# Optimization experiments

Measured on AMD Instinct MI355X. Metric: run time of the kernel, lower is better.

## Reference

```python
import math
import jax, jax.numpy as jnp
from jax import lax

D_MODEL = 1024
BATCH = 8
SEQ = 2048
DEPTH = 2
DEC_BATCH = 128
DEC_SEQ = 8
PAST_LEN = 16384

N_EVEN = (DEPTH + 1) // 2
N_ODD = DEPTH // 2

H_RET = 4
DK_RET = 128
DV_RET = 128
ROPE_BASE = 10000.0
H_HG = 4
DK_HG = 128
DV_HG = 128
IN_EVEN = 2 * H_RET * DK_RET + 2 * H_RET * DV_RET + 2 * H_HG * DK_HG + 2 * H_HG * DV_HG
MIX_EVEN = H_RET * DV_RET + H_HG * DV_HG
H_SSD = 16
P_SSD = 64
N_SSD = 128
G_SSD = 2
D_INNER = H_SSD * P_SSD
CONV_W = 4
CONV_DIM = D_INNER + 2 * G_SSD * N_SSD
S5_GS = 16
S5_WIDTH = D_MODEL // 2
S5_G = S5_WIDTH // S5_GS
S5_P = 64
IN_ODD = D_INNER + CONV_DIM + H_SSD + S5_WIDTH
MIX_ODD = D_INNER + S5_WIDTH
D_FF = 4 * D_MODEL
CHUNK = 128
CHUNK_VEC = 64
EPS = 1e-6


def _rmsnorm(x, w):
    xf = x.astype(jnp.float32)
    y = xf * lax.rsqrt(jnp.mean(xf * xf, axis=-1, keepdims=True) + EPS)
    return (y * w.astype(jnp.float32)).astype(x.dtype)


def _split(x, sizes):
    out, start = [], 0
    for s in sizes:
        out.append(x[..., start:start + s])
        start += s
    return out


def _rope(x, pos):
    half = x.shape[-1] // 2
    inv_freq = ROPE_BASE ** (-jnp.arange(half, dtype=jnp.float32) / half)
    ang = pos[:, None] * inv_freq[None, :]
    cos = jnp.cos(ang)[None, :, None, :]
    sin = jnp.sin(ang)[None, :, None, :]
    x1, x2 = x[..., :half], x[..., half:]
    return jnp.concatenate([x1 * cos - x2 * sin, x1 * sin + x2 * cos], axis=-1)


def _pick_chunk(t, c):
    return c if t % c == 0 else t


def _to_chunks(a, c):
    b, t = a.shape[:2]
    return jnp.moveaxis(a.reshape((b, t // c, c) + a.shape[2:]), 1, 0)


def _from_chunks(a):
    n, b, c = a.shape[:3]
    return jnp.moveaxis(a, 0, 1).reshape((b, n * c) + a.shape[3:])


def _scalar_decay_recurrence(q, k, v, log_a, s0, chunk):
    c = _pick_chunk(q.shape[1], chunk)
    causal = jnp.tril(jnp.ones((c, c), dtype=bool))

    def step(s, blk):
        qc, kc, vc, lc = blk
        cum = jnp.cumsum(lc, axis=1)
        diff = cum[:, :, None, :] - cum[:, None, :, :]
        decay = jnp.exp(jnp.where(causal[None, :, :, None], diff, -jnp.inf))
        scores = jnp.einsum('bthn,bshn->btsh', qc, kc) * decay
        o = (jnp.einsum('btsh,bshp->bthp', scores, vc)
             + jnp.einsum('bthn,bhnp->bthp', qc, s) * jnp.exp(cum)[..., None])
        to_end = jnp.exp(cum[:, -1:, :] - cum)
        s_new = (s * jnp.exp(cum[:, -1, :])[:, :, None, None]
                 + jnp.einsum('bshn,bshp->bhnp', kc * to_end[..., None], vc))
        return s_new, o

    blocks = (_to_chunks(q, c), _to_chunks(k, c), _to_chunks(v, c), _to_chunks(log_a, c))
    s_t, o = lax.scan(step, s0, blocks)
    return _from_chunks(o), s_t


def _vector_decay_recurrence(q, k, v, log_f, s0, chunk):
    c = _pick_chunk(q.shape[1], chunk)
    causal = jnp.tril(jnp.ones((c, c), dtype=bool))

    def step(s, blk):
        qc, kc, vc, lc = blk
        cum = jnp.cumsum(lc, axis=1)
        diff = cum[:, :, None] - cum[:, None]
        decay = jnp.exp(jnp.where(causal[None, :, :, None, None], diff, -jnp.inf))
        scores = jnp.einsum('btshk,bshk->btsh', qc[:, :, None] * decay, kc)
        o = (jnp.einsum('btsh,bshv->bthv', scores, vc)
             + jnp.einsum('bthk,bhkv->bthv', qc * jnp.exp(cum), s))
        s_new = (s * jnp.exp(cum[:, -1])[..., None]
                 + jnp.einsum('bshk,bshv->bhkv', kc * jnp.exp(cum[:, -1:] - cum), vc))
        return s_new, o

    blocks = (_to_chunks(q, c), _to_chunks(k, c), _to_chunks(v, c), _to_chunks(log_f, c))
    s_t, o = lax.scan(step, s0, blocks)
    return _from_chunks(o), s_t


def _linear_combine(e1, e2):
    a1, b1 = e1
    a2, b2 = e2
    return a1 * a2, a2 * b1 + b2


def _s5(u, h0_re, h0_im, lam_re, lam_im, log_step, b_re, b_im, c_re, c_im, d):
    f32 = jnp.float32
    lam = lax.complex(lam_re.astype(f32), lam_im.astype(f32))
    dt = jnp.exp(log_step.astype(f32))[:, None]
    lam_bar = jnp.exp(lam * dt)
    b_bar = ((lam_bar - 1.0) / lam)[..., None] * lax.complex(b_re.astype(f32), b_im.astype(f32))
    bu = jnp.einsum('btgc,gpc->btgp', u.astype(jnp.complex64), b_bar)
    h0 = lax.complex(h0_re.astype(f32), h0_im.astype(f32))
    bu = bu.at[:, 0].add(lam_bar * h0)
    a = jnp.broadcast_to(lam_bar, bu.shape)
    _, hs = lax.associative_scan(_linear_combine, (a, bu), axis=1)
    c = lax.complex(c_re.astype(f32), c_im.astype(f32))
    y = jnp.einsum('btgp,gcp->btgc', hs, c).real + d.astype(f32).reshape(S5_G, S5_GS) * u
    h_last = hs[:, -1]
    return y, h_last.real, h_last.imag


def _even_mixer(h, pos, s_ret, s_hg, w_in, w_out, ret_norm_w, hg_norm_w, lb):
    f32 = jnp.float32
    bsz, t, _ = h.shape
    proj = jnp.einsum('btd,de->bte', h, w_in)
    q_r, k_r, v_r, g_r, q_h, f_h, i_h, g_h = _split(
        proj, [H_RET * DK_RET] * 2 + [H_RET * DV_RET] * 2 + [H_HG * DK_HG] * 2 + [H_HG * DV_HG] * 2)
    q_r = _rope(q_r.astype(f32).reshape(bsz, t, H_RET, DK_RET), pos)
    k_r = _rope(k_r.astype(f32).reshape(bsz, t, H_RET, DK_RET), pos) * (DK_RET ** -0.5)
    v_r = v_r.astype(f32).reshape(bsz, t, H_RET, DV_RET)
    log_gamma = jnp.log1p(-jnp.exp2(-5.0 - jnp.arange(H_RET, dtype=f32)))
    o_r, s_ret_new = _scalar_decay_recurrence(
        q_r, k_r, v_r, jnp.broadcast_to(log_gamma, (bsz, t, H_RET)), s_ret.astype(f32), CHUNK)
    mu = jnp.mean(o_r, axis=-1, keepdims=True)
    var = jnp.mean(jnp.square(o_r - mu), axis=-1, keepdims=True)
    o_r = (o_r - mu) * lax.rsqrt(var + EPS) * ret_norm_w.astype(f32)
    o_r = o_r.reshape(bsz, t, H_RET * DV_RET) * jax.nn.silu(g_r.astype(f32))
    f = lb + (1.0 - lb) * jax.nn.sigmoid(f_h.astype(f32))
    f = f.reshape(bsz, t, H_HG, DK_HG)
    q_h = q_h.astype(f32).reshape(bsz, t, H_HG, DK_HG)
    i_h = i_h.astype(f32).reshape(bsz, t, H_HG, DV_HG)
    o_h, s_hg_new = _vector_decay_recurrence(q_h, 1.0 - f, i_h, jnp.log(f), s_hg.astype(f32), CHUNK_VEC)
    o_h = o_h * lax.rsqrt(jnp.mean(o_h * o_h, axis=-1, keepdims=True) + EPS) * hg_norm_w.astype(f32)
    o_h = o_h.reshape(bsz, t, H_HG * DV_HG) * jax.nn.silu(g_h.astype(f32))
    mix = jnp.concatenate([o_r, o_h], axis=-1).astype(h.dtype)
    out = jnp.einsum('bte,ed->btd', mix, w_out)
    return out, s_ret_new.astype(s_ret.dtype), s_hg_new.astype(s_hg.dtype)


def _odd_mixer(h, s_ssm, s_conv, s_re, s_im, w_in, w_out, conv_w, conv_b, dt_bias, a_log, d_ssm,
               ssm_norm_w, lam_re, lam_im, log_step, b_re, b_im, c_re, c_im, s5_d, w_glu, b_glu):
    f32 = jnp.float32
    bsz, t, _ = h.shape
    proj = jnp.einsum('btd,de->bte', h, w_in)
    z, xbc, dt, u = _split(proj, [D_INNER, CONV_DIM, H_SSD, S5_WIDTH])
    xbc_in = jnp.concatenate([s_conv.astype(f32), xbc.astype(f32)], axis=1)
    conv = lax.conv_general_dilated(
        xbc_in, conv_w.astype(f32)[:, None, :], window_strides=(1,), padding='VALID',
        dimension_numbers=('NWC', 'WIO', 'NWC'), feature_group_count=CONV_DIM)
    conv_new = xbc_in[:, -(CONV_W - 1):]
    xbc = jax.nn.silu(conv + conv_b.astype(f32))
    xs, bm, cm = _split(xbc, [D_INNER, G_SSD * N_SSD, G_SSD * N_SSD])
    xs = xs.reshape(bsz, t, H_SSD, P_SSD)
    bm = jnp.repeat(bm.reshape(bsz, t, G_SSD, N_SSD), H_SSD // G_SSD, axis=2)
    cm = jnp.repeat(cm.reshape(bsz, t, G_SSD, N_SSD), H_SSD // G_SSD, axis=2)
    dt = jax.nn.softplus(dt.astype(f32) + dt_bias.astype(f32))
    a = -jnp.exp(a_log.astype(f32))
    y, s_ssm_new = _scalar_decay_recurrence(cm, bm, xs * dt[..., None], dt * a, s_ssm.astype(f32), CHUNK)
    y = y + d_ssm.astype(f32)[:, None] * xs
    y = y.reshape(bsz, t, D_INNER) * jax.nn.silu(z.astype(f32))
    yg = y.reshape(bsz, t, G_SSD, D_INNER // G_SSD)
    yg = yg * lax.rsqrt(jnp.mean(yg * yg, axis=-1, keepdims=True) + EPS)
    y = yg.reshape(bsz, t, D_INNER) * ssm_norm_w.astype(f32)
    yd, re_new, im_new = _s5(u.astype(f32).reshape(bsz, t, S5_G, S5_GS), s_re, s_im, lam_re, lam_im,
                             log_step, b_re, b_im, c_re, c_im, s5_d)
    g = jax.nn.gelu(yd.reshape(bsz, t, S5_WIDTH))
    yd = g * jax.nn.sigmoid(jnp.einsum('bte,ef->btf', g, w_glu.astype(f32)) + b_glu.astype(f32))
    mix = jnp.concatenate([y, yd], axis=-1).astype(h.dtype)
    out = jnp.einsum('bte,ed->btd', mix, w_out)
    return (out, s_ssm_new.astype(s_ssm.dtype), conv_new.astype(s_conv.dtype),
            re_new.astype(s_re.dtype), im_new.astype(s_im.dtype))


def _ffn(h, w_up, w_down):
    return jnp.einsum('btf,fd->btd', jnp.square(jax.nn.relu(jnp.einsum('btd,df->btf', h, w_up))), w_down)


def _forward(x, pos_offset, s_ret, s_hg, s_ssm, s_conv, s_re, s_im, p):
    t = x.shape[1]
    pos = jnp.arange(pos_offset, pos_offset + t, dtype=jnp.float32)
    lb_all = jnp.cumsum(jax.nn.softmax(p['hgrn_lower_bounds'].astype(jnp.float32), axis=0), axis=0)
    ret_l, hg_l, ssm_l, conv_l, re_l, im_l = [], [], [], [], [], []
    h = x
    for layer in range(DEPTH):
        i = layer // 2
        hn = _rmsnorm(h, p['norm_mix_pre'][layer])
        if layer % 2 == 0:
            mix, sr, sh = _even_mixer(hn, pos, s_ret[i], s_hg[i], p['w_in_even'][i], p['w_out_even'][i],
                                      p['ret_norm_w'][i], p['hgrn_norm_w'][i], lb_all[i])
            ret_l.append(sr)
            hg_l.append(sh)
# ... rest of the reference not shown
```

## Files before the change

### kernel.hip

```cpp
#include <hip/hip_runtime.h>
#include <hip/hip_cooperative_groups.h>
#include <cstdio>
namespace cg = cooperative_groups;

typedef unsigned short bf16_t;
typedef short bf16x8 __attribute__((ext_vector_type(8)));
typedef float f32x4 __attribute__((ext_vector_type(4)));
typedef unsigned u32x4 __attribute__((ext_vector_type(4)));

#define NTHR 512
#ifndef REPS
#define REPS 1
#endif
#ifndef REPO
#define REPO 1
#endif
#ifndef REPC
#define REPC 1
#endif
#ifndef REPR
#define REPR 1
#endif
#ifndef REPG
#define REPG 1
#endif
#define HALF_LDS 73728
#ifndef REP0
#define REP0 1
#endif
#ifndef REPS
#define REPS 1
#endif
#ifndef REPO
#define REPO 1
#endif
#ifndef REPC
#define REPC 1
#endif
#ifndef REPY
#define REPY 21
#endif
#define ROWS 17408
#define EPSV 1e-6f
#define TIDX(w) ((w) * 64 + (int)__builtin_amdgcn_mbcnt_hi(~0u, __builtin_amdgcn_mbcnt_lo(~0u, 0u)))

constexpr size_t W_IN = 0;
constexpr size_t W_OUT0 = 8388608;
constexpr size_t W_GLU = 6815744;
constexpr size_t W_OUT1 = 7340032;
constexpr size_t W_UP = 10485760;
constexpr size_t W_DOWN = 18874368;
constexpr size_t OFF_A = 29360128;
constexpr size_t OFF_GBUF = OFF_A + 111411200;
constexpr size_t OFF_ST = OFF_A + 142606336;
constexpr size_t OFF_H = OFF_ST + 67108864;
constexpr size_t OFF_SM = OFF_H + 53477376;
constexpr size_t OFF_ROPE = OFF_SM;
constexpr size_t OFF_ROWSS = OFF_SM + 1052672;
constexpr size_t OFF_SSDST = OFF_SM + 1331200;
constexpr size_t OFF_DTBUF = OFF_SM + 1470464;
constexpr size_t OFF_LB = OFF_SM + 2584576;
constexpr size_t OFF_S5TAB = OFF_SM + 2586624;
constexpr size_t OFF_S5E = OFF_SM + 2897920;
constexpr size_t OFF_S5H = OFF_SM + 9189376;
constexpr size_t OFF_BAR = OFF_SM + 15480832;

constexpr size_t O_RET = 17825792, O_HG = 26738688, O_SSM = 35651584, O_CONV = 53477376, O_S5RE = 54104064, O_S5IM = 54382592;

struct Params {
  const float *x_prompt, *x_sample, *state_ret, *state_hgrn, *state_ssm, *state_conv, *state_s5_re, *state_s5_im;
  const float *norm_mix_pre, *norm_mix_post, *norm_ffn_pre, *norm_ffn_post;
  const float *w_in_even, *w_out_even, *ret_norm_w, *hgrn_lb, *hgrn_norm_w, *w_in_odd, *conv_w, *conv_b, *dt_bias, *a_log, *d_ssm, *ssm_norm_w;
  const float *s5_lam_re, *s5_lam_im, *s5_log_step, *s5_b_re, *s5_b_im, *s5_c_re, *s5_c_im, *s5_d, *w_glu, *b_glu, *w_out_odd, *w_ffn_up, *w_ffn_down;
  float* out;
  char* ws;
};

__device__ __forceinline__ bf16_t f2bf(float f) { unsigned r; asm("v_cvt_pk_bf16_f32 %0, %1, %1" : "=v"(r) : "v"(f)); return (bf16_t)(r & 0xffffu); }
__device__ __forceinline__ float bf2f(bf16_t h) { return __uint_as_float(((unsigned)h) << 16); }
__device__ __forceinline__ unsigned pack2(float a, float b) { unsigned r; asm("v_cvt_pk_bf16_f32 %0, %1, %2" : "=v"(r) : "v"(a), "v"(b)); return r; }
__device__ __forceinline__ float lo2f(unsigned u) { return __uint_as_float(u << 16); }
__device__ __forceinline__ float hi2f(unsigned u) { return __uint_as_float(u & 0xffff0000u); }
__device__ __forceinline__ float sigm(float x) { return 1.f / (1.f + __expf(-x)); }
__device__ __forceinline__ float siluf(float x) { return x / (1.f + __expf(-x)); }
__device__ __forceinline__ void store4bf(bf16_t* p, float a, float b, float c, float d) { uint2 v; v.x = pack2(a, b); v.y = pack2(c, d); *(uint2*)p = v; }

__device__ __forceinline__ float shx(float v, int mask) {
  int l = (int)__builtin_amdgcn_mbcnt_hi(~0u, __builtin_amdgcn_mbcnt_lo(~0u, 0u));
  asm volatile("" : "+v"(l));
  return __int_as_float(__builtin_amdgcn_ds_bpermute((l ^ mask) << 2, __float_as_int(v)));
}

template <int MT, int NT>
__device__ __forceinline__ void wmma_sw(f32x4 (&acc)[MT][NT], const bf16_t* A, int lda, const bf16_t* B, int ldb, int K, int lane) {
  const int r = lane & 15, kq = (lane >> 4) * 8;
  for (int k0 = 0; k0 < K; k0 += 32) {
    bf16x8 af[MT], bfr[NT];
#pragma unroll
    for (int mt = 0; mt < MT; ++mt) af[mt] = *(const bf16x8*)(A + (mt * 16 + r) * lda + k0 + kq);
#pragma unroll
    for (int nt = 0; nt < NT; ++nt) bfr[nt] = *(const bf16x8*)(B + (nt * 16 + r) * ldb + k0 + kq);
#pragma unroll
    for (int mt = 0; mt < MT; ++mt)
#pragma unroll
      for (int nt = 0; nt < NT; ++nt) acc[mt][nt] = __builtin_amdgcn_mfma_f32_16x16x32_bf16(bfr[nt], af[mt], acc[mt][nt], 0, 0, 0);
  }
}
template <int MT, int NT>
__device__ __forceinline__ void wmma_ns(f32x4 (&acc)[MT][NT], const bf16_t* A, int lda, const bf16_t* B, int ldb, int K, int lane) {
  const int r = lane & 15, kq = (lane >> 4) * 8;
  for (int k0 = 0; k0 < K; k0 += 32) {
    bf16x8 af[MT], bfr[NT];
#pragma unroll
    for (int mt = 0; mt < MT; ++mt) af[mt] = *(const bf16x8*)(A + (mt * 16 + r) * lda + k0 + kq);
#pragma unroll
    for (int nt = 0; nt < NT; ++nt) bfr[nt] = *(const bf16x8*)(B + (nt * 16 + r) * ldb + k0 + kq);
#pragma unroll
    for (int mt = 0; mt < MT; ++mt)
#pragma unroll
      for (int nt = 0; nt < NT; ++nt) acc[mt][nt] = __builtin_amdgcn_mfma_f32_16x16x32_bf16(af[mt], bfr[nt], acc[mt][nt], 0, 0, 0);
  }
}

__device__ __forceinline__ void gemm_kstep(f32x4 (&acc)[4][8], const bf16_t* A, const bf16_t* B, int lane) {
  const int r = lane & 15, kq = (lane >> 4) * 8;
  bf16x8 af[4];
#pragma unroll
  for (int mt = 0; mt < 4; ++mt) af[mt] = *(const bf16x8*)(A + (mt * 16 + r) * 72 + kq);
#pragma unroll
  for (int nh = 0; nh < 2; ++nh) {
    bf16x8 bfr[4];
#pragma unroll
    for (int nt = 0; nt < 4; ++nt) bfr[nt] = *(const bf16x8*)(B + ((nh * 4 + nt) * 16 + r) * 72 + kq);
#pragma unroll
    for (int nt = 0; nt < 4; ++nt)
#pragma unroll
      for (int mt = 0; mt < 4; ++mt) acc[mt][nh * 4 + nt] = __builtin_amdgcn_mfma_f32_16x16x32_bf16(bfr[nt], af[mt], acc[mt][nh * 4 + nt], 0, 0, 0);
  }
}

template <class Epi>
__device__ __forceinline__ void gemm_phase(const bf16_t* A, int lda, const bf16_t* Bt, int ldb, int nMt, int nNt, int K, const Epi& epi, char* smem, int wvs) {
  bf16_t* As = (bf16_t*)smem;
  bf16_t* Bs = As + 2 * 256 * 72;
  int tid_ = TIDX(wvs); asm volatile("" : "+v"(tid_)); const int tid = tid_, lane = tid & 63, wave = tid >> 6;
  const int wr = wave >> 1, wc = wave & 1;
  const int ntiles = nMt * nNt, nk = K >> 6;
  const int lrow = tid >> 3, lcc = (tid & 7) * 8;
  const unsigned toffA = (unsigned)(lrow * lda + lcc), toffB = (unsigned)(lrow * ldb + lcc);
  for (int tile = blockIdx.x; tile < ntiles; tile += gridDim.x) {
    const int pm = tile / nNt, pn = tile - pm * nNt;
    const bf16_t* Ab = A + (size_t)(pm * 256) * lda;
    const bf16_t* Bb = Bt + (size_t)(pn * 256) * ldb;
    f32x4 acc[4][8];
#pragma unroll
    for (int i = 0; i < 4; ++i)
#pragma unroll
      for (int j = 0; j < 8; ++j) acc[i][j] = (f32x4){0.f, 0.f, 0.f, 0.f};
    u32x4 rg[4];
#pragma unroll
    for (int i = 0; i < 4; ++i) rg[i] = *(const u32x4*)(Ab + (size_t)(i * 64) * lda + toffA);
#pragma unroll
    for (int i = 0; i < 4; ++i) *(u32x4*)(As + (lrow + i * 64) * 72 + lcc) = rg[i];
#pragma unroll
    for (int i = 0; i < 4; ++i) rg[i] = *(const u32x4*)(Bb + (size_t)(i * 64) * ldb + toffB);
#pragma unroll
    for (int i = 0; i < 4; ++i) *(u32x4*)(Bs + (lrow + i * 64) * 72 + lcc) = rg[i];
    __syncthreads();
#pragma unroll 1
    for (int kt = 0; kt < nk; ++kt) {
      const int cur = kt & 1;
      const int kn = (kt + 1 < nk ? kt + 1 : kt) * 64;
      bf16_t* Ad = As + (cur ^ 1) * 256 * 72; bf16_t* Bd = Bs + (cur ^ 1) * 256 * 72;
#pragma unroll
      for (int i = 0; i < 4; ++i) rg[i] = *(const u32x4*)(Ab + ((size_t)(i * 64) * lda + kn) + toffA);
      __builtin_amdgcn_sched_barrier(0);
      gemm_kstep(acc, As + cur * 256 * 72 + wr * 64 * 72, Bs + cur * 256 * 72 + wc * 128 * 72, lane);
      __builtin_amdgcn_sched_barrier(0);
#pragma unroll
      for (int i = 0; i < 4; ++i) *(u32x4*)(Ad + (lrow + i * 64) * 72 + lcc) = rg[i];
#pragma unroll
      for (int i = 0; i < 4; ++i) rg[i] = *(const u32x4*)(Bb + ((size_t)(i * 64) * ldb + kn) + toffB);
      __builtin_amdgcn_sched_barrier(0);
      gemm_kstep(acc, As + cur * 256 * 72 + wr * 64 * 72 + 32, Bs + cur * 256 * 72 + wc * 128 * 72 + 32, lane);
      __builtin_amdgcn_sched_barrier(0);
#pragma unroll
      for (int i = 0; i < 4; ++i) *(u32x4*)(Bd + (lrow + i * 64) * 72 + lcc) = rg[i];
      __syncthreads();
    }
    int er_ = pm * 256 + wr * 64, ec_ = pn * 256 + wc * 128, el_ = lane;
    asm volatile("" : "+v"(er_), "+v"(ec_), "+v"(el_));
    epi(acc, er_, ec_, el_);
  }
}

struct EpiInEven {
  bf16_t* proj; const float* rope; const float* lb;
  template <int MT> __device__ __forceinline__ void operator()(f32x4 (&acc)[MT][8], int rbase, int cbase, int lane) const {
    const int sec = cbase >> 9, head = (cbase >> 7) & 3, r = lane & 15, cq = (lane >> 4) * 4;
#pragma unroll
    for (int mt = 0; mt < MT; ++mt) {
      __builtin_amdgcn_sched_barrier(0);
      const int row = rbase + mt * 16 + r;
      bf16_t* dst = proj + (size_t)row * 4096 + cbase + cq;
      if (sec < 2) {
        const int pidx = row < 16384 ? (row & 2047) : 2048 + ((row - 16384) & 7);
        const float* ct = rope + pidx * 128 + cq;
        const float sc = sec == 1 ? 0.08838834764831845f : 1.f;
#pragma unroll
        for (int nt = 0; nt < 4; ++nt) {
          const float4 c4 = *(const float4*)(ct + nt * 16), s4 = *(const float4*)(ct + 64 + nt * 16);
          const f32x4 x1 = acc[mt][nt], x2 = acc[mt][nt + 4];
          store4bf(dst + nt * 16, (x1[0] * c4.x - x2[0] * s4.x) * sc, (x1[1] * c4.y - x2[1] * s4.y) * sc, (x1[2] * c4.z - x2[2] * s4.z) * sc, (x1[3] * c4.w - x2[3] * s4.w) * sc);
          store4bf(dst + 64 + nt * 16, (x1[0] * s4.x + x2[0] * c4.x) * sc, (x1[1] * s4.y + x2[1] * c4.y) * sc, (x1[2] * s4.z + x2[2] * c4.z) * sc, (x1[3] * s4.w + x2[3] * c4.w) * sc);
        }
      } else if (sec == 5) {
#pragma unroll
        for (int nt = 0; nt < 8; ++nt) {
          const float4 l4 = *(const float4*)(lb + head * 128 + nt * 16 + cq);
          const f32x4 x = acc[mt][nt];
          store4bf(dst + nt * 16, __logf(l4.x + (1.f - l4.x) * sigm(x[0])), __logf(l4.y + (1.f - l4.y) * sigm(x[1])), __logf(l4.z + (1.f - l4.z) * sigm(x[2])), __logf(l4.w + (1.f - l4.w) * sigm(x[3])));
        }
      } else {
#pragma unroll
        for (int nt = 0; nt < 8; ++nt) { const f32x4 x = acc[mt][nt]; store4bf(dst + nt * 16, x[0], x[1], x[2], x[3]); }
      }
    }
  }
};
struct EpiOut {
  bf16_t* t0; float* rowss;
  template <int MT> __device__ __forceinline__ void operator()(f32x4 (&acc)[MT][8], int rbase, int cbase, int lane) const {
    const int r = lane & 15, cq = (lane >> 4) * 4;
#pragma unroll
    for (int mt = 0; mt < MT; ++mt) {
      __builtin_amdgcn_sched_barrier(0);
      const int row = rbase + mt * 16 + r;
      bf16_t* dst = t0 + (size_t)row * 1024 + cbase + cq;
      float ss = 0.f;
#pragma unroll
      for (int nt = 0; nt < 8; ++nt) { const f32x4 x = acc[mt][nt]; ss += x[0] * x[0] + x[1] * x[1] + x[2] * x[2] + x[3] * x[3]; store4bf(dst + nt * 16, x[0], x[1], x[2], x[3]); }
      ss += shx(ss, 16); ss += shx(ss, 32);
      if (lane < 16) atomicAdd(rowss + row, ss * (1.f / REPG));
    }
  }
};
struct EpiUp {
  bf16_t* act;
  template <int MT> __device__ __forceinline__ void operator()(f32x4 (&acc)[MT][8], int rbase, int cbase, int lane) const {
    const int r = lane & 15, cq = (lane >> 4) * 4;
#pragma unroll
    for (int mt = 0; mt < MT; ++mt) {
      __builtin_amdgcn_sched_barrier(0);
      bf16_t* dst = act + (size_t)(rbase + mt * 16 + r) * 4096 + cbase + cq;
#pragma unroll
      for (int nt = 0; nt < 8; ++nt) { f32x4 x = acc[mt][nt];
#pragma unroll
        for (int j = 0; j < 4; ++j) { float v = fmaxf(x[j], 0.f); x[j] = v * v; }
        store4bf(dst + nt * 16, x[0], x[1], x[2], x[3]); }
    }
  }
};
struct EpiInOdd {
  bf16_t* proj; float* dtbuf;
  template <int MT> __device__ __forceinline__ void operator()(f32x4 (&acc)[MT][8], int rbase, int cbase, int lane) const {
    const int r = lane & 15, cq = (lane >> 4) * 4;
#pragma unroll
    for (int mt = 0; mt < MT; ++mt) {
      __builtin_amdgcn_sched_barrier(0);
      const int row = rbase + mt * 16 + r;
      bf16_t* dst = proj + (size_t)row * 3200 + cbase + cq;
#pragma unroll
      for (int nt = 0; nt < 8; ++nt) { const f32x4 x = acc[mt][nt]; if (cbase + nt * 16 < 3200) store4bf(dst + nt * 16, x[0], x[1], x[2], x[3]); }
      if (cbase == 2560) { const f32x4 x = acc[mt][0]; *(float4*)(dtbuf + (size_t)row * 16 + cq) = make_float4(x[0], x[1], x[2], x[3]); }
    }
  }
};
struct EpiGlu {
  const bf16_t* gbuf; const float* bglu; bf16_t* mix;
  template <int MT> __device__ __forceinline__ void operator()(f32x4 (&acc)[MT][8], int rbase, int cbase, int lane) const {
    const int r = lane & 15, cq = (lane >> 4) * 4;
#pragma unroll
    for (int mt = 0; mt < MT; ++mt) {
      __builtin_amdgcn_sched_barrier(0);
      const int row = rbase + mt * 16 + r;
#pragma unroll
      for (int nt = 0; nt < 8; ++nt) {
        const int col = cbase + nt * 16 + cq;
        const f32x4 x = acc[mt][nt];
        const uint2 g2 = *(const uint2*)(gbuf + (size_t)row * 512 + col);
        const float4 b4 = *(const float4*)(bglu + col);
// ... 299 lines not shown
    const int id = tid + i * 256, s = id >> 4, c8 = id & 15;
    uint4 q4 = z4, k4 = z4;
    if (s < L) { q4 = *(const uint4*)(src + (size_t)(row0 + s) * ld + qcol + c8 * 8); k4 = *(const uint4*)(src + (size_t)(row0 + s) * ld + kcol + c8 * 8); }
    *(uint4*)(Q + s * 136 + c8 * 8) = q4; *(uint4*)(Kb + s * 136 + c8 * 8) = k4;
  }
  uint4 vr[NVC];
#pragma unroll
  for (int i = 0; i < NVC; ++i) { const int id = tid + i * 256, s = id / VCR, c8 = id % VCR; uint4 t_ = z4; if (s < L) t_ = *(const uint4*)(src + (size_t)(row0 + s) * ld + vcol + c8 * 8); vr[i] = t_; }
  if (c < 256) {
    const bf16_t* stg = (const bf16_t*)(p.ws + OFF_ST) + (MODE == 1 ? (size_t)256 * 4 * 128 * 128 : 0) + ((size_t)(c * HH + h) * PF) * 128;
#pragma unroll
    for (int i = 0; i < PF / 16; ++i) { const int id = tid + i * 256, pr = id >> 4, c8 = id & 15; *(uint4*)(STb + pr * 136 + c8 * 8) = *(const uint4*)(stg + (size_t)pr * 128 + c8 * 8); }
  } else {
    const float* sg = (MODE == 0 ? p.state_ret : MODE == 1 ? p.state_hgrn : p.state_ssm) + (size_t)((c - 256) * HH + h) * 128 * PF;
    for (int id = tid; id < 128 * (PF / 4); id += 256) {
      const int n = id / (PF / 4), p4 = (id % (PF / 4)) * 4;
      const float4 v = *(const float4*)(sg + (size_t)n * PF + p4);
      STb[(p4 + 0) * 136 + n] = f2bf(v.x); STb[(p4 + 1) * 136 + n] = f2bf(v.y); STb[(p4 + 2) * 136 + n] = f2bf(v.z); STb[(p4 + 3) * 136 + n] = f2bf(v.w);
    }
  }
  if (MODE == 2 && tid < 64) {
    float dt = 0.f;
    if (tid < L) { const float x = ((const float*)(p.ws + OFF_DTBUF))[(size_t)(row0 + tid) * 16 + h] + p.dt_bias[h]; dt = x > 20.f ? x : log1pf(__expf(x)); }
    dtv[tid] = dt; av[tid] = -expf(p.a_log[h]) * dt;
  }
  __syncthreads();
  if (MODE == 1) {
    const int kn = tid & 127, half = tid >> 7;
    float s_ = 0.f;
    for (int s = half * 32; s < half * 32 + 32; ++s) s_ += bf2f(Kb[s * 136 + kn]);
    tot[half * 128 + kn] = s_;
    __syncthreads();
    float cum = half == 1 ? tot[kn] : 0.f;
    for (int s = half * 32; s < half * 32 + 32; ++s) {
      const float lf = bf2f(Kb[s * 136 + kn]);
      cum += lf;
      Q[s * 136 + kn] = f2bf(bf2f(Q[s * 136 + kn]) * __expf(cum));
      Kb[s * 136 + kn] = f2bf((1.f - __expf(lf)) * __expf(-cum));
    }
    __syncthreads();
  }
  if (MODE == 2) {
    if (tid < 64) { float cs = 0.f; for (int r = 0; r <= tid; ++r) cs += av[r]; cumv[tid] = cs; }
    __syncthreads();
  }
  f32x4 ai[1][NTP], asc[1][4];
#pragma unroll
  for (int j = 0; j < NTP; ++j) ai[0][j] = (f32x4){0.f, 0.f, 0.f, 0.f};
#pragma unroll
  for (int j = 0; j < 4; ++j) asc[0][j] = (f32x4){0.f, 0.f, 0.f, 0.f};
  wmma_sw<1, NTP>(ai, Q + wave * 16 * 136, 136, STb, 136, 128, lane);
  wmma_sw<1, 4>(asc, Q + wave * 16 * 136, 136, Kb, 136, 128, lane);
  const int t = wave * 16 + (lane & 15), sq4 = (lane >> 4) * 4;
  float ct = 0.f;
  if (MODE == 2) ct = cumv[t];
#pragma unroll
  for (int nt = 0; nt < 4; ++nt)
#pragma unroll
    for (int j = 0; j < 4; ++j) {
      const int s = nt * 16 + sq4 + j;
      float v = asc[0][nt][j];
      if (s > t) v = 0.f;
      else if (MODE == 0) v *= exp2f((float)(t - s) * l2g);
      else if (MODE == 2) v *= __expf(ct - cumv[s]) * dtv[s];
      asc[0][nt][j] = v;
    }
  __syncthreads();
  bf16_t* Pb = STb; bf16_t* VT = Kb;
#pragma unroll
  for (int nt = 0; nt < 4; ++nt) store4bf(Pb + t * 72 + nt * 16 + sq4, asc[0][nt][0], asc[0][nt][1], asc[0][nt][2], asc[0][nt][3]);
#pragma unroll
  for (int i = 0; i < NVC; ++i) {
    const int id = tid + i * 256, s = id / VCR, c8 = id % VCR; const uint4 v = vr[i];
    bf16_t* d = VT + (c8 * 8) * 72 + s;
    d[0] = (bf16_t)(v.x & 0xffff); d[72] = (bf16_t)(v.x >> 16); d[144] = (bf16_t)(v.y & 0xffff); d[216] = (bf16_t)(v.y >> 16);
    d[288] = (bf16_t)(v.z & 0xffff); d[360] = (bf16_t)(v.z >> 16); d[432] = (bf16_t)(v.w & 0xffff); d[504] = (bf16_t)(v.w >> 16);
  }
  __syncthreads();
  f32x4 ao[1][NTP];
#pragma unroll
  for (int j = 0; j < NTP; ++j) ao[0][j] = (f32x4){0.f, 0.f, 0.f, 0.f};
  wmma_sw<1, NTP>(ao, Pb + wave * 16 * 72, 72, VT, 72, 64, lane);
  float fi = 1.f;
  if (MODE == 0) fi = exp2f((float)(t + 1) * l2g);
  if (MODE == 2) fi = __expf(ct);
  const int row = row0 + t;
  const bool valid = t < L;
  if (MODE == 0 || MODE == 1) {
    float s1 = 0.f, s2 = 0.f;
#pragma unroll
    for (int nt = 0; nt < NTP; ++nt)
#pragma unroll
      for (int j = 0; j < 4; ++j) { const float o = ao[0][nt][j] + fi * ai[0][nt][j]; ao[0][nt][j] = o; s1 += o; s2 += o * o; }
    s1 += shx(s1, 16); s1 += shx(s1, 32); s2 += shx(s2, 16); s2 += shx(s2, 32);
    float mu = 0.f, rs;
    if (MODE == 0) { mu = s1 * (1.f / 128.f); const float var = fmaxf(s2 * (1.f / 128.f) - mu * mu, 0.f); rs = rsqrtf(var + EPSV); }
    else rs = rsqrtf(s2 * (1.f / 128.f) + EPSV);
    if (valid) {
      const float* nw = (MODE == 0 ? p.ret_norm_w : p.hgrn_norm_w) + h * 128;
      const int gcol = (MODE == 0 ? 1536 : 3584) + h * 128;
      bf16_t* mix = (bf16_t*)(p.ws + OFF_H) + (size_t)row * 1024 + (MODE == 0 ? 0 : 512) + h * 128;
#pragma unroll
      for (int nt = 0; nt < NTP; ++nt) {
        const int pp = nt * 16 + sq4;
        const float4 w4 = *(const float4*)(nw + pp);
        const uint2 g2 = *(const uint2*)(src + (size_t)row * ld + gcol + pp);
        store4bf(mix + pp, (ao[0][nt][0] - mu) * rs * w4.x * siluf(lo2f(g2.x)), (ao[0][nt][1] - mu) * rs * w4.y * siluf(hi2f(g2.x)),
                 (ao[0][nt][2] - mu) * rs * w4.z * siluf(lo2f(g2.y)), (ao[0][nt][3] - mu) * rs * w4.w * siluf(hi2f(g2.y)));
      }
    }
  } else {
    const float Dh = p.d_ssm[h];
    bf16_t* zy = (bf16_t*)(p.ws + OFF_A) + (size_t)row * 3200 + h * 64;
    float s2 = 0.f;
    if (valid) {
#pragma unroll
      for (int nt = 0; nt < NTP; ++nt) {
        const int pp = nt * 16 + sq4;
        const uint2 x2 = *(const uint2*)(src + (size_t)row * ld + vcol + pp);
        const uint2 z2 = *(const uint2*)(zy + pp);
        const float y0 = (ao[0][nt][0] + fi * ai[0][nt][0] + Dh * lo2f(x2.x)) * siluf(lo2f(z2.x));
        const float y1 = (ao[0][nt][1] + fi * ai[0][nt][1] + Dh * hi2f(x2.x)) * siluf(hi2f(z2.x));
        const float y2 = (ao[0][nt][2] + fi * ai[0][nt][2] + Dh * lo2f(x2.y)) * siluf(lo2f(z2.y));
        const float y3 = (ao[0][nt][3] + fi * ai[0][nt][3] + Dh * hi2f(x2.y)) * siluf(hi2f(z2.y));
        s2 += y0 * y0 + y1 * y1 + y2 * y2 + y3 * y3;
        store4bf(zy + pp, y0, y1, y2, y3);
      }
    }
    s2 += shx(s2, 16); s2 += shx(s2, 32);
    if (valid && lane < 16) atomicAdd((float*)(p.ws + OFF_SSDST) + (size_t)row * 2 + (h >> 3), s2);
  }
  __syncthreads();
}

template <int OUT>
__device__ __forceinline__ void s5_unit(const Params& p, int c, int gq, char* smem, int wvs) {
  float* Uf = (float*)smem;
  bf16_t* HSall = (bf16_t*)(smem + 16384);
  bf16_t* CMall = (bf16_t*)(smem + 16384 + 34816);
  int tid_ = TIDX(wvs) & 255; asm volatile("" : "+v"(tid_)); const int tid = tid_, lane = tid & 63, wave = tid >> 6;
  int row0, L; chunk_geom(c, row0, L);
  const bf16_t* proj = (const bf16_t*)(p.ws + OFF_A);
#pragma unroll
  for (int i = 0; i < 2; ++i) {
    const int id = tid + i * 256, s = id >> 3, c8 = id & 7;
    uint4 v = make_uint4(0, 0, 0, 0);
    if (s < L) v = *(const uint4*)(proj + (size_t)(row0 + s) * 3200 + 2576 + gq * 64 + c8 * 8);
    float* d = Uf + s * 64 + c8 * 8;
    d[0] = lo2f(v.x); d[1] = hi2f(v.x); d[2] = lo2f(v.y); d[3] = hi2f(v.y); d[4] = lo2f(v.z); d[5] = hi2f(v.z); d[6] = lo2f(v.w); d[7] = hi2f(v.w);
  }
  const int g = gq * 4 + wave, gp = g * 64 + lane;
  const float* tab = (const float*)(p.ws + OFF_S5TAB);
  const float lr = tab[gp], li = tab[2048 + gp];
  float bbr[16], bbi[16];
#pragma unroll
  for (int q = 0; q < 4; ++q) {
    const float4 a = *(const float4*)(tab + 4096 + gp * 16 + q * 4), b = *(const float4*)(tab + 4096 + 32768 + gp * 16 + q * 4);
    bbr[q * 4] = a.x; bbr[q * 4 + 1] = a.y; bbr[q * 4 + 2] = a.z; bbr[q * 4 + 3] = a.w;
    bbi[q * 4] = b.x; bbi[q * 4 + 1] = b.y; bbi[q * 4 + 2] = b.z; bbi[q * 4 + 3] = b.w;
  }
  float hr = 0.f, hi = 0.f;
  bf16_t* HS = HSall + wave * 32 * 136; bf16_t* CM = CMall + wave * 16 * 136;
  if (OUT) {
    const float2 h0 = *(const float2*)((const float*)(p.ws + OFF_S5H) + ((size_t)c * 2048 + gp) * 2);
    hr = h0.x; hi = h0.y;
#pragma unroll
    for (int ch = 0; ch < 16; ++ch) { CM[ch * 136 + lane] = f2bf(p.s5_c_re[(g * 16 + ch) * 64 + lane]); CM[ch * 136 + 64 + lane] = f2bf(-p.s5_c_im[(g * 16 + ch) * 64 + lane]); }
  }
  __syncthreads();
  const int nhalf = OUT ? ((L + 31) >> 5) : 1, tl = OUT ? 32 : 64;
  for (int hf = 0; hf < nhalf; ++hf) {
    for (int tt = 0; tt < tl; ++tt) {
      const int t = hf * 32 + tt;
      if (t < L) {
        const float* up = Uf + t * 64 + wave * 16;
        float bur = 0.f, bui = 0.f;
#pragma unroll
        for (int q = 0; q < 4; ++q) {
          const float4 u4 = *(const float4*)(up + q * 4);
          bur += bbr[q * 4] * u4.x + bbr[q * 4 + 1] * u4.y + bbr[q * 4 + 2] * u4.z + bbr[q * 4 + 3] * u4.w;
          bui += bbi[q * 4] * u4.x + bbi[q * 4 + 1] * u4.y + bbi[q * 4 + 2] * u4.z + bbi[q * 4 + 3] * u4.w;
        }
        const float nr = lr * hr - li * hi + bur, ni = lr * hi + li * hr + bui;
        hr = nr; hi = ni;
      }
      if (OUT) { HS[tt * 136 + lane] = f2bf(t < L ? hr : 0.f); HS[tt * 136 + 64 + lane] = f2bf(t < L ? hi : 0.f); }
    }
    if (OUT) {
      __syncthreads();
      f32x4 ay[2][1];
      ay[0][0] = (f32x4){0.f, 0.f, 0.f, 0.f}; ay[1][0] = (f32x4){0.f, 0.f, 0.f, 0.f};
      wmma_sw<2, 1>(ay, HS, 136, CM, 136, 128, lane);
      bf16_t* gbuf = (bf16_t*)(p.ws + OFF_GBUF);
#pragma unroll
      for (int mt = 0; mt < 2; ++mt) {
        const int t = hf * 32 + mt * 16 + (lane & 15), ch0 = (lane >> 4) * 4;
        if (t < L) {
          const float4 u4 = *(const float4*)(Uf + t * 64 + wave * 16 + ch0);
          const float4 d4 = *(const float4*)(p.s5_d + g * 16 + ch0);
          float y[4] = {ay[mt][0][0] + d4.x * u4.x, ay[mt][0][1] + d4.y * u4.y, ay[mt][0][2] + d4.z * u4.z, ay[mt][0][3] + d4.w * u4.w};
#pragma unroll
          for (int j = 0; j < 4; ++j) { const float x = y[j], uu = 0.7978845608028654f * (x + 0.044715f * x * x * x); y[j] = x / (1.f + __expf(-2.f * uu)); }
          store4bf(gbuf + (size_t)(row0 + t) * 512 + g * 16 + ch0, y[0], y[1], y[2], y[3]);
        }
      }
      __syncthreads();
    }
  }
  if (!OUT) { *(float2*)((float*)(p.ws + OFF_S5E) + ((size_t)c * 2048 + gp) * 2) = make_float2(hr, hi); }
  __syncthreads();
}

__device__ __forceinline__ void s5_prefix(const Params& p, int gt) {
  const int sq = gt >> 11, rem = gt & 2047;
  const float* tab = (const float*)(p.ws + OFF_S5TAB);
  const float* e = (const float*)(p.ws + OFF_S5E);
  float* hs = (float*)(p.ws + OFF_S5H);
  float hr = 0.f, hi = 0.f;
  if (sq < 8) {
    const float lr = tab[69632 + rem], li = tab[71680 + rem];
    for (int n = 0; n < 32; ++n) {
      const size_t idx = ((size_t)(sq * 32 + n) * 2048 + rem) * 2;
      *(float2*)(hs + idx) = make_float2(hr, hi);
      const float2 ev = *(const float2*)(e + idx);
      const float nr = lr * hr - li * hi + ev.x, ni = lr * hi + li * hr + ev.y; hr = nr; hi = ni;
    }
  } else {
    const float lr = tab[73728 + rem], li = tab[75776 + rem];
    hr = p.state_s5_re[(size_t)(sq - 8) * 2048 + rem]; hi = p.state_s5_im[(size_t)(sq - 8) * 2048 + rem];
    const size_t idx = ((size_t)(256 + sq - 8) * 2048 + rem) * 2;
    *(float2*)(hs + idx) = make_float2(hr, hi);
    const float2 ev = *(const float2*)(e + idx);
    const float nr = lr * hr - li * hi + ev.x, ni = lr * hi + li * hr + ev.y; hr = nr; hi = ni;
  }
  p.out[O_S5RE + (size_t)sq * 2048 + rem] = hr;
  p.out[O_S5IM + (size_t)sq * 2048 + rem] = hi;
}

__device__ __forceinline__ void conv_phase(const Params& p, int wvs) {
  const bf16_t* proj = (const bf16_t*)(p.ws + OFF_A);
  bf16_t* xc = (bf16_t*)(p.ws + OFF_H);
  int tq_ = TIDX(wvs); asm volatile("" : "+v"(tq_)); const int gt = blockIdx.x * NTHR + tq_, nt = gridDim.x * NTHR;
  for (int it = gt; it < ROWS * 192; it += nt) {
    const int row = it / 192, c = (it % 192) * 8;
    int t, T, sq;
    if (row < 16384) { t = row & 2047; T = 2048; sq = row >> 11; } else { t = (row - 16384) & 7; T = 8; sq = 8 + ((row - 16384) >> 3); }
    float a[8];
    { const float4 b0 = *(const float4*)(p.conv_b + c), b1 = *(const float4*)(p.conv_b + c + 4); a[0] = b0.x; a[1] = b0.y; a[2] = b0.z; a[3] = b0.w; a[4] = b1.x; a[5] = b1.y; a[6] = b1.z; a[7] = b1.w; }
    float cur[8];
#pragma unroll
    for (int j = 0; j < 4; ++j) {
      const int tt = t - 3 + j;
      float x[8];
      if (tt >= 0) {
        const uint4 v = *(const uint4*)(proj + (size_t)(row - 3 + j) * 3200 + 1024 + c);
        x[0] = lo2f(v.x); x[1] = hi2f(v.x); x[2] = lo2f(v.y); x[3] = hi2f(v.y); x[4] = lo2f(v.z); x[5] = hi2f(v.z); x[6] = lo2f(v.w); x[7] = hi2f(v.w);
      } else if (sq >= 8) {
        const float* sc = p.state_conv + ((size_t)(sq - 8) * 3 + (3 + tt)) * 1536 + c;
        const float4 v0 = *(const float4*)sc, v1 = *(const float4*)(sc + 4);
        x[0] = v0.x; x[1] = v0.y; x[2] = v0.z; x[3] = v0.w; x[4] = v1.x; x[5] = v1.y; x[6] = v1.z; x[7] = v1.w;
      } else {
#pragma unroll
        for (int e = 0; e < 8; ++e) x[e] = 0.f;
      }
      const float4 w0 = *(const float4*)(p.conv_w + j * 1536 + c), w1 = *(const float4*)(p.conv_w + j * 1536 + c + 4);
      a[0] += w0.x * x[0]; a[1] += w0.y * x[1]; a[2] += w0.z * x[2]; a[3] += w0.w * x[3]; a[4] += w1.x * x[4]; a[5] += w1.y * x[5]; a[6] += w1.z * x[6]; a[7] += w1.w * x[7];
      if (j == 3) {
#pragma unroll
        for (int e = 0; e < 8; ++e) cur[e] = x[e];
      }
    }
    uint4 o; o.x = pack2(siluf(a[0]), siluf(a[1])); o.y = pack2(siluf(a[2]), siluf(a[3])); o.z = pack2(siluf(a[4]), siluf(a[5])); o.w = pack2(siluf(a[6]), siluf(a[7]));
    *(uint4*)(xc + (size_t)row * 1536 + c) = o;
    if (t >= T - 3) {
      float* d = p.out + O_CONV + ((size_t)sq * 3 + (t - (T - 3))) * 1536 + c;
      *(float4*)d = make_float4(cur[0], cur[1], cur[2], cur[3]); *(float4*)(d + 4) = make_float4(cur[4], cur[5], cur[6], cur[7]);
    }
  }
}

__device__ __forceinline__ void ssdnorm_phase(const Params& p, int wvs) {
  const bf16_t* proj = (const bf16_t*)(p.ws + OFF_A);
  bf16_t* mix = (bf16_t*)(p.ws + OFF_H);
  const float* st = (const float*)(p.ws + OFF_SSDST);
  int tq_ = TIDX(wvs); asm volatile("" : "+v"(tq_)); const int gt = blockIdx.x * NTHR + tq_, nt = gridDim.x * NTHR;
  for (int it = gt; it < ROWS * 128; it += nt) {
    const int row = it >> 7, c = (it & 127) * 8;
    const float r = rsqrtf(st[(size_t)row * 2 + (c >> 9)] * (1.f / 512.f) + EPSV);
    const uint4 v = *(const uint4*)(proj + (size_t)row * 3200 + c);
    const float4 w0 = *(const float4*)(p.ssm_norm_w + c), w1 = *(const float4*)(p.ssm_norm_w + c + 4);
    uint4 o; o.x = pack2(lo2f(v.x) * r * w0.x, hi2f(v.x) * r * w0.y); o.y = pack2(lo2f(v.y) * r * w0.z, hi2f(v.y) * r * w0.w);
    o.z = pack2(lo2f(v.z) * r * w1.x, hi2f(v.z) * r * w1.y); o.w = pack2(lo2f(v.w) * r * w1.z, hi2f(v.w) * r * w1.w);
    *(uint4*)(mix + (size_t)row * 1536 + c) = o;
  }
}


#define XB_TMO      128
#define XB_XCNT(j)  (256  + 64 * (j))
#define XB_XSUB(j)  (1280 + 64 * (j))
#define XB_XGEN(j)  (2304 + 64 * (j))
#define XB_TOP      3328
#define XB_TOPGEN   3392
#define XCD_BAR_WORDS 3456
#define XB_SPIN_CAP (1u << 18)
#define LAS __attribute__((address_space(3)))
__device__ __forceinline__ unsigned xb_ld(unsigned* p)              { return __hip_atomic_load(p, __ATOMIC_RELAXED, __HIP_MEMORY_SCOPE_AGENT); }
__device__ __forceinline__ unsigned xb_add(unsigned* p, unsigned v) { return __hip_atomic_fetch_add(p, v, __ATOMIC_RELAXED, __HIP_MEMORY_SCOPE_AGENT); }
__device__ __forceinline__ unsigned xb_xcc_id() { return (unsigned)__builtin_amdgcn_s_getreg((3 << 11) | 20) & 0xFu; }
#define XB_SPIN(cond, bar) do { unsigned _sp = 0; while (cond) { __builtin_amdgcn_s_sleep(1); \
    if ((++_sp & 255u) == 0u) { if (xb_ld(&(bar)[XB_TMO])) break; if (_sp > XB_SPIN_CAP) { atomicAdd(&(bar)[XB_TMO], 1u); break; } } } } while (0)
struct XcdBarrier { unsigned* bar; unsigned x; volatile LAS unsigned* st; };
__device__ __forceinline__ XcdBarrier xcd_barrier_post(unsigned* bar, volatile LAS unsigned* st, int wvs) {
    XcdBarrier b; b.bar = bar; b.x = xb_xcc_id(); b.st = st;
    if (TIDX(wvs) == 0) (void)xb_add(&bar[XB_XCNT(b.x)], 1u);
    return b;
}
__device__ __forceinline__ void xcd_barrier_complete(unsigned* bar, unsigned x, unsigned& nloc, unsigned& nx) {
    const unsigned G = gridDim.x * gridDim.y * gridDim.z;
    unsigned sum, cnt, mine, sp = 0u;
    for (;;) {
        sum = 0u; cnt = 0u; mine = 0u;
#pragma unroll
        for (unsigned j = 0; j < 16; ++j) { const unsigned c = xb_ld(&bar[XB_XCNT(j)]); sum += c; cnt += (c > 0u) ? 1u : 0u; mine = (j == x) ? c : mine; }
        if (sum == G) break;
        __builtin_amdgcn_s_sleep(1);
        if ((++sp & 255u) == 0u) { if (xb_ld(&bar[XB_TMO])) break; if (sp > XB_SPIN_CAP) { atomicAdd(&bar[XB_TMO], 1u); break; } }
    }
    nloc = mine > 0u ? mine : 1u; nx = cnt > 0u ? cnt : 1u;
}
__device__ __forceinline__ void xcd_barrier(const XcdBarrier& b, int wvs) {
    asm volatile("s_waitcnt vmcnt(0)" ::: "memory");
    __syncthreads();
    if (TIDX(wvs) == 0) {
        unsigned* bar = b.bar;
        __builtin_amdgcn_s_waitcnt(0);
        unsigned nloc = b.st[0], nx = b.st[1];
        if (nloc == 0u) { xcd_barrier_complete(bar, b.x, nloc, nx); b.st[0] = nloc; b.st[1] = nx; }
        const unsigned old = xb_add(&bar[XB_XSUB(b.x)], 1u);
        const unsigned gen = old / nloc;
        if (old + 1u == (gen + 1u) * nloc) {
            __builtin_amdgcn_fence(__ATOMIC_RELEASE, "agent");
            asm volatile("s_waitcnt vmcnt(0)" ::: "memory");
            const unsigned og = xb_add(&bar[XB_TOP], 1u);
            const unsigned tg = og / nx;
            if (og + 1u == (tg + 1u) * nx) xb_add(&bar[XB_TOPGEN], 1u);
            else XB_SPIN(xb_ld(&bar[XB_TOPGEN]) == tg, bar);
            __builtin_amdgcn_fence(__ATOMIC_ACQUIRE, "agent");
            xb_add(&bar[XB_XGEN(b.x)], 1u);
            asm volatile("s_waitcnt vmcnt(0)" ::: "memory");
        } else {
            XB_SPIN(xb_ld(&bar[XB_XGEN(b.x)]) == gen, bar);
            __builtin_amdgcn_fence(__ATOMIC_ACQUIRE, "agent");
            asm volatile("s_waitcnt vmcnt(0)" ::: "memory");
        }
    }
    __syncthreads();
}


__device__ __forceinline__ Params ldp() {
  auto kp = __builtin_amdgcn_kernarg_segment_ptr();
  asm volatile("" : "+s"(kp));
  Params q;
  __builtin_memcpy(&q, (const void*)kp, sizeof(Params));
  return q;
}

__global__ void __launch_bounds__(NTHR, 2) fwd_megakernel(Params p_) {
  extern __shared__ __attribute__((aligned(16))) char smem[];
  cg::grid_group grid = cg::this_grid();
  if (p_.ws == nullptr) grid.sync();
  volatile LAS unsigned* xst = (volatile LAS unsigned*)(smem + 2 * HALF_LDS);
  const int wvs = __builtin_amdgcn_readfirstlane(threadIdx.x >> 6);
  if (TIDX(wvs) == 0) { xst[0] = 0u; xst[1] = 0u; xst[2] = 0u; xst[3] = 0u; }
  __syncthreads();
  const XcdBarrier xb = xcd_barrier_post((unsigned*)(p_.ws + OFF_BAR), xst, wvs);
  const int half = wvs >> 2;
  const int G = gridDim.x * 2, bid = blockIdx.x * 2 + half;
  char* hs = smem + half * HALF_LDS;
#define PH_BEGIN const Params p = ldp(); bf16_t* bufA = (bf16_t*)(p.ws + OFF_A); bf16_t* bufH = (bf16_t*)(p.ws + OFF_H); bf16_t* t0 = (bf16_t*)(p.ws + OFF_ST); \
    float* rowss = (float*)(p.ws + OFF_ROWSS); float* hbuf = p.out; (void)bufA; (void)bufH; (void)t0; (void)rowss; (void)hbuf;

  {
  PH_BEGIN
  prep_tables(p, wvs);
  wconv(p.w_in_even, 1024, 4096, 4096, (bf16_t*)(p.ws + W_IN), hs, wvs);
  wconv(p.w_out_even, 1024, 1024, 1024, (bf16_t*)(p.ws + W_OUT0), hs, wvs);
  wconv(p.w_ffn_up, 1024, 4096, 4096, (bf16_t*)(p.ws + W_UP), hs, wvs);
  wconv(p.w_ffn_down, 4096, 1024, 1024, (bf16_t*)(p.ws + W_DOWN), hs, wvs);
  rowpass_phase(nullptr, nullptr, nullptr, p.x_prompt, p.x_sample, nullptr, p.norm_mix_pre, bufH, wvs);
  }
  xcd_barrier(xb, wvs);
  {
  PH_BEGIN
  { EpiInEven e{bufA, (const float*)(p.ws + OFF_ROPE), (const float*)(p.ws + OFF_LB)};
    for (int rep_ = 0; rep_ < REPG; ++rep_) { gemm_phase(bufH, 1024, (const bf16_t*)(p.ws + W_IN), 1024, 64, 16, 1024, e, smem, wvs); gemm_tail(bufH, 1024, (const bf16_t*)(p.ws + W_IN), 1024, 32, 1024, e, smem, wvs, 64 * 16); } }
  }
  xcd_barrier(xb, wvs);
  {
  PH_BEGIN
  for (int rep_ = 0; rep_ < REPS; ++rep_) {
    if (bid < 256) {
      const int v = bid;
      const int ps = v & 3, m = (v >> 2) & 1, h = (v >> 3) & 3, sq = v >> 5;
      if (m == 0) state_unit<0>(p, sq, h, ps, hs, wvs); else state_unit<1>(p, sq, h, ps, hs, wvs);
    }
    const int nsh = bid < 256 ? 2 : 14, j0 = bid < 256 ? bid : 512 + (bid - 256);
    for (int i = 0; i < nsh; ++i) {
      const int v = j0 + 256 * i;
      const int ps = v & 3, m = (v >> 2) & 1, h = (v >> 3) & 3, sq = 8 + (v >> 5);
      if (m == 0) state_unit<0>(p, sq, h, ps, hs, wvs); else state_unit<1>(p, sq, h, ps, hs, wvs);
    }
  }
  }
  xcd_barrier(xb, wvs);
  {
  PH_BEGIN
  for (int rep_ = 0; rep_ < REPO; ++rep_)
  for (int u = bid; u < 384 * 8; u += G) {
    const int h = u & 3, m = (u >> 2) & 1, c = u >> 3;
    if (m == 0) out_unit<0>(p, c, h, hs, wvs); else out_unit<1>(p, c, h, hs, wvs);
  }
  }
  xcd_barrier(xb, wvs);
  {
  PH_BEGIN
  { EpiOut e{t0, rowss};
    for (int rep_ = 0; rep_ < REPG; ++rep_) { gemm_phase(bufH, 1024, (const bf16_t*)(p.ws + W_OUT0), 1024, 64, 4, 1024, e, smem, wvs); gemm_tail(bufH, 1024, (const bf16_t*)(p.ws + W_OUT0), 1024, 8, 1024, e, smem, wvs, 64 * 4); } }
// ... 119 lines not shown
```

Measured before the change: 2.554 ms.

## Slide conv window over 32-row segments, batch GEMM B loads, pack S5 recurrence

```diff
diff --git a/kernel.hip b/kernel.hip
--- a/kernel.hip
+++ b/kernel.hip
@@ -7,6 +7,7 @@
 typedef short bf16x8 __attribute__((ext_vector_type(8)));
 typedef float f32x4 __attribute__((ext_vector_type(4)));
 typedef unsigned u32x4 __attribute__((ext_vector_type(4)));
+typedef float f32x2 __attribute__((ext_vector_type(2)));
 
 #define NTHR 512
 #ifndef REPS
@@ -124,19 +125,16 @@
 
 __device__ __forceinline__ void gemm_kstep(f32x4 (&acc)[4][8], const bf16_t* A, const bf16_t* B, int lane) {
   const int r = lane & 15, kq = (lane >> 4) * 8;
-  bf16x8 af[4];
+  bf16x8 af[4], bfr[8];
 #pragma unroll
   for (int mt = 0; mt < 4; ++mt) af[mt] = *(const bf16x8*)(A + (mt * 16 + r) * 72 + kq);
 #pragma unroll
-  for (int nh = 0; nh < 2; ++nh) {
-    bf16x8 bfr[4];
-#pragma unroll
-    for (int nt = 0; nt < 4; ++nt) bfr[nt] = *(const bf16x8*)(B + ((nh * 4 + nt) * 16 + r) * 72 + kq);
-#pragma unroll
-    for (int nt = 0; nt < 4; ++nt)
-#pragma unroll
-      for (int mt = 0; mt < 4; ++mt) acc[mt][nh * 4 + nt] = __builtin_amdgcn_mfma_f32_16x16x32_bf16(bfr[nt], af[mt], acc[mt][nh * 4 + nt], 0, 0, 0);
-  }
+  for (int nt = 0; nt < 8; ++nt) bfr[nt] = *(const bf16x8*)(B + (nt * 16 + r) * 72 + kq);
+  __builtin_amdgcn_sched_barrier(0);
+#pragma unroll
+  for (int nt = 0; nt < 8; ++nt)
+#pragma unroll
+    for (int mt = 0; mt < 4; ++mt) acc[mt][nt] = __builtin_amdgcn_mfma_f32_16x16x32_bf16(bfr[nt], af[mt], acc[mt][nt], 0, 0, 0);
 }
 
 template <class Epi>
@@ -742,12 +740,11 @@
   const int g = gq * 4 + wave, gp = g * 64 + lane;
   const float* tab = (const float*)(p.ws + OFF_S5TAB);
   const float lr = tab[gp], li = tab[2048 + gp];
-  float bbr[16], bbi[16];
+  f32x2 bb2[16];
 #pragma unroll
   for (int q = 0; q < 4; ++q) {
     const float4 a = *(const float4*)(tab + 4096 + gp * 16 + q * 4), b = *(const float4*)(tab + 4096 + 32768 + gp * 16 + q * 4);
-    bbr[q * 4] = a.x; bbr[q * 4 + 1] = a.y; bbr[q * 4 + 2] = a.z; bbr[q * 4 + 3] = a.w;
-    bbi[q * 4] = b.x; bbi[q * 4 + 1] = b.y; bbi[q * 4 + 2] = b.z; bbi[q * 4 + 3] = b.w;
+    bb2[q * 4] = (f32x2){a.x, b.x}; bb2[q * 4 + 1] = (f32x2){a.y, b.y}; bb2[q * 4 + 2] = (f32x2){a.z, b.z}; bb2[q * 4 + 3] = (f32x2){a.w, b.w};
   }
   float hr = 0.f, hi = 0.f;
   bf16_t* HS = HSall + wave * 32 * 136; bf16_t* CM = CMall + wave * 16 * 136;
@@ -758,21 +755,22 @@
     for (int ch = 0; ch < 16; ++ch) { CM[ch * 136 + lane] = f2bf(p.s5_c_re[(g * 16 + ch) * 64 + lane]); CM[ch * 136 + 64 + lane] = f2bf(-p.s5_c_im[(g * 16 + ch) * 64 + lane]); }
   }
   __syncthreads();
-  const int nhalf = OUT ? ((L + 31) >> 5) : 1, tl = OUT ? 32 : 64;
+  const int nhalf = OUT ? ((L + 31) >> 5) : 1, tl = OUT ? 32 : L;
   for (int hf = 0; hf < nhalf; ++hf) {
+#pragma unroll 4
     for (int tt = 0; tt < tl; ++tt) {
       const int t = hf * 32 + tt;
-      if (t < L) {
+      {
         const float* up = Uf + t * 64 + wave * 16;
-        float bur = 0.f, bui = 0.f;
+        f32x2 b0 = (f32x2){0.f, 0.f}, b1 = (f32x2){0.f, 0.f};
 #pragma unroll
         for (int q = 0; q < 4; ++q) {
-          const float4 u4 = *(const float4*)(up + q * 4);
-          bur += bbr[q * 4] * u4.x + bbr[q * 4 + 1] * u4.y + bbr[q * 4 + 2] * u4.z + bbr[q * 4 + 3] * u4.w;
-          bui += bbi[q * 4] * u4.x + bbi[q * 4 + 1] * u4.y + bbi[q * 4 + 2] * u4.z + bbi[q * 4 + 3] * u4.w;
+          const f32x4 u4 = *(const f32x4*)(up + q * 4);
+          b0 += bb2[q * 4] * u4[0]; b1 += bb2[q * 4 + 1] * u4[1]; b0 += bb2[q * 4 + 2] * u4[2]; b1 += bb2[q * 4 + 3] * u4[3];
         }
-        const float nr = lr * hr - li * hi + bur, ni = lr * hi + li * hr + bui;
-        hr = nr; hi = ni;
+        b0 += b1;
+        const float nr = lr * hr - li * hi + b0[0], ni = lr * hi + li * hr + b0[1];
+        if (t < L) { hr = nr; hi = ni; }
       }
       if (OUT) { HS[tt * 136 + lane] = f2bf(t < L ? hr : 0.f); HS[tt * 136 + 64 + lane] = f2bf(t < L ? hi : 0.f); }
     }
@@ -831,40 +829,54 @@
   const bf16_t* proj = (const bf16_t*)(p.ws + OFF_A);
   bf16_t* xc = (bf16_t*)(p.ws + OFF_H);
   int tq_ = TIDX(wvs); asm volatile("" : "+v"(tq_)); const int gt = blockIdx.x * NTHR + tq_, nt = gridDim.x * NTHR;
-  for (int it = gt; it < ROWS * 192; it += nt) {
-    const int row = it / 192, c = (it % 192) * 8;
-    int t, T, sq;
-    if (row < 16384) { t = row & 2047; T = 2048; sq = row >> 11; } else { t = (row - 16384) & 7; T = 8; sq = 8 + ((row - 16384) >> 3); }
-    float a[8];
-    { const float4 b0 = *(const float4*)(p.conv_b + c), b1 = *(const float4*)(p.conv_b + c + 4); a[0] = b0.x; a[1] = b0.y; a[2] = b0.z; a[3] = b0.w; a[4] = b1.x; a[5] = b1.y; a[6] = b1.z; a[7] = b1.w; }
-    float cur[8];
+  for (int task = gt; task < 544 * 192; task += nt) {
+    const int seg = task / 192, c = (task - seg * 192) * 8, rowb = seg * 32;
+    float w[4][8], bia[8];
 #pragma unroll
     for (int j = 0; j < 4; ++j) {
-      const int tt = t - 3 + j;
-      float x[8];
-      if (tt >= 0) {
-        const uint4 v = *(const uint4*)(proj + (size_t)(row - 3 + j) * 3200 + 1024 + c);
-        x[0] = lo2f(v.x); x[1] = hi2f(v.x); x[2] = lo2f(v.y); x[3] = hi2f(v.y); x[4] = lo2f(v.z); x[5] = hi2f(v.z); x[6] = lo2f(v.w); x[7] = hi2f(v.w);
-      } else if (sq >= 8) {
-        const float* sc = p.state_conv + ((size_t)(sq - 8) * 3 + (3 + tt)) * 1536 + c;
-        const float4 v0 = *(const float4*)sc, v1 = *(const float4*)(sc + 4);
-        x[0] = v0.x; x[1] = v0.y; x[2] = v0.z; x[3] = v0.w; x[4] = v1.x; x[5] = v1.y; x[6] = v1.z; x[7] = v1.w;
-      } else {
-#pragma unroll
-        for (int e = 0; e < 8; ++e) x[e] = 0.f;
-      }
       const float4 w0 = *(const float4*)(p.conv_w + j * 1536 + c), w1 = *(const float4*)(p.conv_w + j * 1536 + c + 4);
-      a[0] += w0.x * x[0]; a[1] += w0.y * x[1]; a[2] += w0.z * x[2]; a[3] += w0.w * x[3]; a[4] += w1.x * x[4]; a[5] += w1.y * x[5]; a[6] += w1.z * x[6]; a[7] += w1.w * x[7];
-      if (j == 3) {
-#pragma unroll
-        for (int e = 0; e < 8; ++e) cur[e] = x[e];
-      }
-    }
-    uint4 o; o.x = pack2(siluf(a[0]), siluf(a[1])); o.y = pack2(siluf(a[2]), siluf(a[3])); o.z = pack2(siluf(a[4]), siluf(a[5])); o.w = pack2(siluf(a[6]), siluf(a[7]));
-    *(uint4*)(xc + (size_t)row * 1536 + c) = o;
-    if (t >= T - 3) {
-      float* d = p.out + O_CONV + ((size_t)sq * 3 + (t - (T - 3))) * 1536 + c;
-      *(float4*)d = make_float4(cur[0], cur[1], cur[2], cur[3]); *(float4*)(d + 4) = make_float4(cur[4], cur[5], cur[6], cur[7]);
+      w[j][0] = w0.x; w[j][1] = w0.y; w[j][2] = w0.z; w[j][3] = w0.w; w[j][4] = w1.x; w[j][5] = w1.y; w[j][6] = w1.z; w[j][7] = w1.w;
+    }
+    { const float4 b0 = *(const float4*)(p.conv_b + c), b1 = *(const float4*)(p.conv_b + c + 4); bia[0] = b0.x; bia[1] = b0.y; bia[2] = b0.z; bia[3] = b0.w; bia[4] = b1.x; bia[5] = b1.y; bia[6] = b1.z; bia[7] = b1.w; }
+    float x0[8], x1[8], x2[8];
+    if (rowb < 16384 && (rowb & 2047) != 0) {
+      const u32x4 v0 = *(const u32x4*)(proj + (size_t)(rowb - 3) * 3200 + 1024 + c), v1 = *(const u32x4*)(proj + (size_t)(rowb - 2) * 3200 + 1024 + c), v2 = *(const u32x4*)(proj + (size_t)(rowb - 1) * 3200 + 1024 + c);
+#pragma unroll
+      for (int e = 0; e < 4; ++e) { x0[2 * e] = lo2f(v0[e]); x0[2 * e + 1] = hi2f(v0[e]); x1[2 * e] = lo2f(v1[e]); x1[2 * e + 1] = hi2f(v1[e]); x2[2 * e] = lo2f(v2[e]); x2[2 * e + 1] = hi2f(v2[e]); }
+    } else {
+#pragma unroll
+      for (int e = 0; e < 8; ++e) { x0[e] = 0.f; x1[e] = 0.f; x2[e] = 0.f; }
+    }
+    u32x4 nxt = *(const u32x4*)(proj + (size_t)rowb * 3200 + 1024 + c);
+    for (int r = 0; r < 32; ++r) {
+      const int row = rowb + r;
+      const u32x4 cv = nxt;
+      if (r + 1 < 32) nxt = *(const u32x4*)(proj + (size_t)(row + 1) * 3200 + 1024 + c);
+      int t, T, sq;
+      if (row < 16384) { t = row & 2047; T = 2048; sq = row >> 11; } else { t = (row - 16384) & 7; T = 8; sq = 8 + ((row - 16384) >> 3); }
+      if (t == 0) {
+        if (sq >= 8) {
+          const float* sc = p.state_conv + (size_t)(sq - 8) * 3 * 1536 + c;
+          const float4 a0 = *(const float4*)sc, a1 = *(const float4*)(sc + 4), b0 = *(const float4*)(sc + 1536), b1 = *(const float4*)(sc + 1540), c0 = *(const float4*)(sc + 3072), c1 = *(const float4*)(sc + 3076);
+          x0[0] = a0.x; x0[1] = a0.y; x0[2] = a0.z; x0[3] = a0.w; x0[4] = a1.x; x0[5] = a1.y; x0[6] = a1.z; x0[7] = a1.w;
+          x1[0] = b0.x; x1[1] = b0.y; x1[2] = b0.z; x1[3] = b0.w; x1[4] = b1.x; x1[5] = b1.y; x1[6] = b1.z; x1[7] = b1.w;
+          x2[0] = c0.x; x2[1] = c0.y; x2[2] = c0.z; x2[3] = c0.w; x2[4] = c1.x; x2[5] = c1.y; x2[6] = c1.z; x2[7] = c1.w;
+        } else {
+#pragma unroll
+          for (int e = 0; e < 8; ++e) { x0[e] = 0.f; x1[e] = 0.f; x2[e] = 0.f; }
+        }
+      }
+      float cur[8], o[8];
+#pragma unroll
+      for (int e = 0; e < 4; ++e) { cur[2 * e] = lo2f(cv[e]); cur[2 * e + 1] = hi2f(cv[e]); }
+#pragma unroll
+      for (int e = 0; e < 8; ++e) { o[e] = siluf(bia[e] + w[0][e] * x0[e] + w[1][e] * x1[e] + w[2][e] * x2[e] + w[3][e] * cur[e]); x0[e] = x1[e]; x1[e] = x2[e]; x2[e] = cur[e]; }
+      u32x4 ov; ov[0] = pack2(o[0], o[1]); ov[1] = pack2(o[2], o[3]); ov[2] = pack2(o[4], o[5]); ov[3] = pack2(o[6], o[7]);
+      *(u32x4*)(xc + (size_t)row * 1536 + c) = ov;
+      if (t >= T - 3) {
+        float* d = p.out + O_CONV + ((size_t)sq * 3 + (t - (T - 3))) * 1536 + c;
+        *(float4*)d = make_float4(cur[0], cur[1], cur[2], cur[3]); *(float4*)(d + 4) = make_float4(cur[4], cur[5], cur[6], cur[7]);
+      }
     }
   }
 }
```

New measurement: 2.434 ms. 4.7% less time.
